# Kernel tuning notes

Measured on AMD Instinct MI355X. Metric: run time of the kernel, lower is better.

The kernel has to match this reference:

```python
import jax, jax.numpy as jnp
from jax import lax
import numpy as np

D_MODEL = 1024
BATCH = 16
SEQ = 256
DEPTH = 2
DEC_BATCH = 4
DEC_SEQ = 1024
PAST_LEN = 512

GRID_W = 64
N_BRANCH = 4
BR_W = D_MODEL // 4
CHUNK = 128
A_GROUPS = 4
A_GD = BR_W // A_GROUPS
RW_HD = 64
RW_HEADS = BR_W // RW_HD
DECAY_RANK = 64
ICL_RANK = 64
ATT_HD = 64
ATT_HEADS = BR_W // ATT_HD
ATT_KV_HEADS = 2
ATT_GROUP = ATT_HEADS // ATT_KV_HEADS
WINDOW = 128
ROPE_BASE = 10000.0
POOL_SIZES = (2, 4, 8, 16)
POOL_GD = BR_W // len(POOL_SIZES)
NORM_EPS = 1e-6
GN_EPS = 64e-5
NEG_INF = -1e30
IN_SIZES = (BR_W, BR_W, BR_W, BR_W, BR_W, DECAY_RANK, ICL_RANK, ATT_HEADS * ATT_HD, ATT_KV_HEADS * ATT_HD, ATT_KV_HEADS * ATT_HD, BR_W, N_BRANCH * BR_W, N_BRANCH * D_MODEL)
IN_W = sum(IN_SIZES)


def rmsnorm(x, g):
    xf = x.astype(jnp.float32)
    y = xf * lax.rsqrt(jnp.mean(xf * xf, axis=-1, keepdims=True) + NORM_EPS)
    return (y * g.astype(jnp.float32)).astype(x.dtype)


def split_in(p):
    cuts = [int(i) for i in np.cumsum(IN_SIZES)[:-1]]
    return jnp.split(p, cuts, axis=-1)


def chunk_mix(u, v, w_s, b_s):
    B, L, _ = u.shape
    nc = L // CHUNK
    vc = v.reshape(B, nc, CHUNK, A_GROUPS, A_GD)
    sv = jnp.einsum('gij,bcjgd->bcigd', w_s, vc) + b_s.T[None, None, :, :, None]
    return u * sv.reshape(B, L, BR_W)


def wkv_scan(s0, r, w, k, v, kk, a, reverse):
    xs = tuple(t.transpose(1, 0, 2, 3) for t in (r, w, k, v, kk, a))

    def step(S, inp):
        r_t, w_t, k_t, v_t, kk_t, a_t = inp
        sa = jnp.einsum('bhvk,bhk->bhv', S, kk_t)
        S = S * w_t[:, :, None, :] - sa[..., None] * (kk_t * a_t)[:, :, None, :] + v_t[..., None] * k_t[:, :, None, :]
        return S, jnp.einsum('bhvk,bhk->bhv', S, r_t)

    s_fin, o = lax.scan(step, s0.astype(jnp.float32), xs, reverse=reverse)
    return s_fin, o.transpose(1, 0, 2, 3)


def rwkv7_mix(r, k, v, wd, ad, s_init, lp):
    B, L, _ = r.shape
    heads = lambda t: t.astype(jnp.float32).reshape(B, L, RW_HEADS, RW_HD)
    r_h, k_h, v_h = heads(r), heads(k), heads(v)
    kk = heads(k * lp['rw_k_k'])
    kk = kk * lax.rsqrt(jnp.sum(kk * kk, axis=-1, keepdims=True) + 1e-12)
    k_a = lp['rw_k_a'].astype(jnp.float32).reshape(RW_HEADS, RW_HD)
    r_k = lp['rw_r_k'].astype(jnp.float32)
    wd_t = jnp.tanh(wd.astype(jnp.float32))
    adf = ad.astype(jnp.float32)
    o_sum = jnp.zeros_like(v_h)
    bonus = jnp.zeros_like(v_h)
    finals = []
    for d, rev in ((0, False), (1, True)):
        w_log = -jax.nn.softplus(-(lp['rw_w0'][d] + wd_t @ lp['rw_w_up'][d])) - 0.5
        decay = heads(jnp.exp(-jnp.exp(w_log)))
        a = heads(jax.nn.sigmoid(lp['rw_a0'][d] + adf @ lp['rw_a_up'][d]))
        k_d = k_h * (1.0 + (a - 1.0) * k_a)
        s_fin, o = wkv_scan(s_init[:, d], r_h, decay, k_d, v_h, kk, a, rev)
        o_sum = o_sum + o
        bonus = bonus + jnp.sum(r_h * k_d * r_k, axis=-1, keepdims=True) * v_h
        finals.append(s_fin)
    mu = jnp.mean(o_sum, axis=-1, keepdims=True)
    var = jnp.mean(jnp.square(o_sum - mu), axis=-1, keepdims=True)
    on = ((o_sum - mu) * lax.rsqrt(var + GN_EPS)).reshape(B, L, BR_W)
    y = on * lp['rw_ln_g'].astype(jnp.float32) + lp['rw_ln_b'].astype(jnp.float32) + bonus.reshape(B, L, BR_W)
    return y.astype(r.dtype), jnp.stack(finals, axis=1)


def sink_probs(s, sink):
    sk = sink.astype(jnp.float32).reshape(ATT_KV_HEADS, ATT_GROUP, 1)
    m = jnp.maximum(jnp.max(s, axis=-1), sk)
    p = jnp.exp(s - m[..., None])
    den = jnp.sum(p, axis=-1) + jnp.exp(sk - m)
    return p / den[..., None]


def rope_1d(x, pos):
    d = x.shape[-1]
    inv = ROPE_BASE ** (-jnp.arange(0, d, 2, dtype=jnp.float32) / d)
    ang = pos[:, None] * inv[None, :]
    cos, sin = jnp.cos(ang)[None, :, None, :], jnp.sin(ang)[None, :, None, :]
    x1, x2 = x[..., : d // 2], x[..., d // 2:]
    return jnp.concatenate([x1 * cos - x2 * sin, x2 * cos + x1 * sin], axis=-1)


def axial_rope(x):
    L = x.shape[1]
    rows = L // GRID_W
    row = jnp.repeat(jnp.arange(rows, dtype=jnp.float32), GRID_W)
    col = jnp.tile(jnp.arange(GRID_W, dtype=jnp.float32), rows)
    xf = x.astype(jnp.float32)
    half = x.shape[-1] // 2
    return jnp.concatenate([rope_1d(xf[..., :half], row), rope_1d(xf[..., half:], col)], axis=-1)


def ctx_attention(q, k, v, sink):
    B, L, _ = q.shape
    nb = L // CHUNK
    scale = ATT_HD ** -0.5
    qb = q.astype(jnp.float32).reshape(B, nb, CHUNK, ATT_KV_HEADS, ATT_GROUP, ATT_HD).transpose(1, 0, 2, 3, 4, 5)
    kf = k.astype(jnp.float32).reshape(B, L, ATT_KV_HEADS, ATT_HD)
    vf = v.astype(jnp.float32).reshape(B, L, ATT_KV_HEADS, ATT_HD)

    def blk(qi):
        s = jnp.einsum('bqhgd,bkhd->bhgqk', qi, kf) * scale
        return jnp.einsum('bhgqk,bkhd->bqhgd', sink_probs(s, sink), vf)

    o = lax.map(blk, qb)
    return o.transpose(1, 0, 2, 3, 4, 5).reshape(B, L, ATT_HEADS * ATT_HD).astype(q.dtype)


def latent_attention(q, k, v, ck, cv, sink):
    B, L, _ = q.shape
    nb = L // CHUNK
    scale = ATT_HD ** -0.5
    qh = axial_rope(q.reshape(B, L, ATT_HEADS, ATT_HD)).reshape(B, nb, CHUNK, ATT_KV_HEADS, ATT_GROUP, ATT_HD)
    kh = axial_rope(k.reshape(B, L, ATT_KV_HEADS, ATT_HD))
    vh = v.astype(jnp.float32).reshape(B, L, ATT_KV_HEADS, ATT_HD)

    def bands(t):
        tp = jnp.pad(t, ((0, 0), (CHUNK, CHUNK), (0, 0), (0, 0))).reshape(B, nb + 2, CHUNK, ATT_KV_HEADS, ATT_HD)
        return jnp.concatenate([tp[:, :-2], tp[:, 1:-1], tp[:, 2:]], axis=2)

    kb, vb = bands(kh), bands(vh)
    blk = jnp.arange(nb)[:, None] * CHUNK
    qpos = blk + jnp.arange(CHUNK)[None, :]
    kpos = blk - CHUNK + jnp.arange(3 * CHUNK)[None, :]
    valid = (jnp.abs(qpos[:, :, None] - kpos[:, None, :]) <= WINDOW) & (kpos[:, None, :] >= 0) & (kpos[:, None, :] < L)
    ckf, cvf = ck.astype(jnp.float32), cv.astype(jnp.float32)
    s_loc = jnp.einsum('bnqhgd,bnkhd->bnhgqk', qh, kb) * scale
    s_loc = jnp.where(valid[None, :, None, None], s_loc, NEG_INF)
    s_ctx = jnp.einsum('bnqhgd,bkhd->bnhgqk', qh, ckf) * scale
    p = sink_probs(jnp.concatenate([s_loc, s_ctx], axis=-1), sink)
    nl = 3 * CHUNK
    o = jnp.einsum('bnhgqk,bnkhd->bnqhgd', p[..., :nl], vb) + jnp.einsum('bnhgqk,bkhd->bnqhgd', p[..., nl:], cvf)
    return o.reshape(B, L, ATT_HEADS * ATT_HD).astype(q.dtype)


def pool_mix(p, pool_w, pool_scale):
    B, L, _ = p.shape
    pg = p.astype(jnp.float32).reshape(B, L, len(POOL_SIZES), POOL_GD)
    t = jnp.arange(L)
    outs = []
    for g, w in enumerate(POOL_SIZES):
        xg = pg[:, :, g]
        cs = jnp.concatenate([jnp.zeros((B, 1, POOL_GD), jnp.float32), jnp.cumsum(xg, axis=1)], axis=1)
        lo = jnp.clip(t - w // 2, 0, L)
        hi = jnp.clip(t - w // 2 + w, 0, L)
        mean = (cs[:, hi] - cs[:, lo]) / (hi - lo).astype(jnp.float32)[None, :, None]
        outs.append(mean - xg)
    d = jnp.stack(outs, axis=2)
    y = jnp.einsum('blgc,gcd->blgd', d, pool_w.astype(jnp.float32)).reshape(B, L, BR_W) * pool_scale.astype(jnp.float32)
    return y.astype(p.dtype)


def trunk_layer(x, cond, lp, ctx=None):
    B, L, _ = x.shape
    mod = jax.nn.silu(cond) @ lp['w_mod'] + lp['b_mod']
    shift, scale, gate = jnp.split(mod[:, None, :], 3, axis=-1)
    h = rmsnorm(x, lp['g_norm']) * (1 + scale) + shift
    (a_u, a_v, b_r, b_k, b_v, b_wd, b_ad, c_q, c_k, c_v, d_p, z, mg) = split_in(h @ lp['w_in'])
    y_a = chunk_mix(a_u, a_v, lp['w_s'], lp['b_s'])
    if ctx is None:
        s0 = jnp.zeros((B, 2, RW_HEADS, RW_HD, RW_HD), jnp.float32)
        y_c = ctx_attention(c_q, c_k, c_v, lp['att_sink'])
    else:
        ck, cv, s0 = ctx
        y_c = latent_attention(c_q, c_k, c_v, ck, cv, lp['att_sink'])
    y_b, s_fin = rwkv7_mix(b_r, b_k, b_v, b_wd, b_ad, s0, lp)
    y_d = pool_mix(d_p, lp['pool_w'], lp['pool_scale'])
    ys = jnp.stack([y_a, y_b, y_c, y_d], axis=2) * jax.nn.silu(z).reshape(B, L, N_BRANCH, BR_W)
    up = jnp.einsum('blnc,ncd->blnd', ys, lp['w_up'])
    merged = jnp.sum(jax.nn.sigmoid(mg.reshape(B, L, N_BRANCH, D_MODEL)) * up, axis=2)
    x = x + gate * (merged @ lp['w_o'])
    ctx_k = c_k.reshape(B, L, ATT_KV_HEADS, ATT_HD)
    ctx_v = c_v.reshape(B, L, ATT_KV_HEADS, ATT_HD)
    return x, ctx_k, ctx_v, s_fin.astype(x.dtype)


def setup_inputs(seed: int = 0) -> dict:
    key = jax.random.key(seed)
    ks = jax.random.split(key, 32)

    def nrm(k, shape, scale):
        return scale * jax.random.normal(k, shape, jnp.float32)

    D = D_MODEL
    NL = DEPTH
    return {
        'x_prompt': nrm(ks[0], (BATCH, SEQ, D), 1.0),
        'x_sample': nrm(ks[1], (DEC_BATCH, DEC_SEQ, D), 1.0),
        'cache_k': nrm(ks[2], (DEC_BATCH, NL, PAST_LEN, ATT_KV_HEADS, ATT_HD), 1.0),
        'cache_v': nrm(ks[3], (DEC_BATCH, NL, PAST_LEN, ATT_KV_HEADS, ATT_HD), 1.0),
        'state_rwkv': nrm(ks[4], (DEC_BATCH, NL, 2, RW_HEADS, RW_HD, RW_HD), 0.3),
        'c': nrm(ks[5], (DEC_BATCH, D), 1.0),
        'c_ctx': nrm(ks[6], (D,), 1.0),
        'w_mod': nrm(ks[7], (NL, D, 3 * D), 0.5 * D ** -0.5),
        'b_mod': nrm(ks[8], (NL, 3 * D), 0.01),
        'g_norm': 1.0 + nrm(ks[9], (NL, D), 0.05),
        'w_in': nrm(ks[10], (NL, D, IN_W), D ** -0.5),
        'w_s': nrm(ks[11], (NL, A_GROUPS, CHUNK, CHUNK), 0.5 * CHUNK ** -0.5),
        'b_s': 1.0 + nrm(ks[12], (NL, A_GROUPS, CHUNK), 0.02),
        'rw_w0': nrm(ks[13], (NL, 2, BR_W), 1.0),
        'rw_w_up': nrm(ks[14], (NL, 2, DECAY_RANK, BR_W), 0.5 * DECAY_RANK ** -0.5),
        'rw_a0': nrm(ks[15], (NL, 2, BR_W), 0.5),
        'rw_a_up': nrm(ks[16], (NL, 2, ICL_RANK, BR_W), 0.5 * ICL_RANK ** -0.5),
        'rw_k_k': 0.85 + nrm(ks[17], (NL, BR_W), 0.05),
        'rw_k_a': 1.0 + nrm(ks[18], (NL, BR_W), 0.05),
        'rw_r_k': nrm(ks[19], (NL, RW_HEADS, RW_HD), 0.1),
        'rw_ln_g': 1.0 + nrm(ks[20], (NL, BR_W), 0.05),
        'rw_ln_b': nrm(ks[21], (NL, BR_W), 0.01),
        'att_sink': nrm(ks[22], (NL, ATT_HEADS), 0.5),
        'pool_w': nrm(ks[23], (NL, len(POOL_SIZES), POOL_GD, POOL_GD), POOL_GD ** -0.5),
# ... rest of the reference not shown
```

## Files before the change

kernel.hip:

```cpp
#include <hip/hip_runtime.h>
#include <hip/hip_cooperative_groups.h>
#include <cstdio>
namespace cg = cooperative_groups;

typedef unsigned short bf16_t;
typedef short bf16x8 __attribute__((ext_vector_type(8)));
typedef short bf16x4 __attribute__((ext_vector_type(4)));
typedef float f32x4 __attribute__((ext_vector_type(4)));
typedef float f32x2 __attribute__((ext_vector_type(2)));
typedef unsigned u32x4 __attribute__((ext_vector_type(4)));
typedef unsigned u32x2 __attribute__((ext_vector_type(2)));

constexpr int NT = 8192, NTP = 4096, DM = 1024, INW = 7296, NA_COLS = 3200, PW = 2176;
constexpr int NTHREADS = 512;
constexpr int C_AU = 0, C_AV = 256, C_BR = 512, C_BK = 768, C_BV = 1024, C_WD = 1280, C_AD = 1344, C_CQ = 1408, C_CK = 1664, C_CV = 1792, C_DP = 1920;
constexpr size_t O_YP = 0, O_YS = 4194304, O_NK = 8388608, O_NV = 9437184, O_NS = 10485760;
constexpr size_t WS_WTIN = 0;
constexpr size_t WS_WTUP = WS_WTIN + (size_t)2 * INW * DM * 2;
constexpr size_t WS_WTO  = WS_WTUP + (size_t)2 * 4 * 1024 * 256 * 2;
constexpr size_t WS_MOD  = WS_WTO + (size_t)2 * 1024 * 1024 * 2;
constexpr size_t WS_ROPE = WS_MOD + (size_t)2 * 5 * 3072 * 4;
constexpr size_t WS_CTR  = WS_ROPE + 64 * 16 * 8;
constexpr size_t WS_H    = WS_CTR + 256;
constexpr size_t WS_P    = WS_H + (size_t)NT * DM * 2;
constexpr size_t WS_Z    = WS_P + (size_t)NT * PW * 4;
constexpr size_t WS_RECS = WS_Z + (size_t)NT * DM * 2;
constexpr size_t WS_RECD = WS_RECS + (size_t)NT * 4 * 192 * 4;
constexpr size_t WS_O    = WS_RECD + (size_t)2 * NT * 4 * 192 * 4;
constexpr size_t WS_BC   = WS_O + (size_t)2 * NT * 256 * 4;
constexpr size_t WS_YS   = WS_BC + (size_t)NT * 4 * 4;
constexpr size_t WS_END  = WS_YS + (size_t)NT * DM * 2;
constexpr size_t WS_MERGED = WS_P;
constexpr size_t RECD_STRIDE = (size_t)NT * 4 * 192;

constexpr int LDS_BYTES = 110592;

struct Params {
    const float* in[28];
    float* out;
    unsigned char* ws;
};

__device__ __forceinline__ int TID() { int t = threadIdx.x; asm volatile("" : "+v"(t)); return t; }
__device__ __forceinline__ unsigned cvt_pk_bf16(float lo, float hi) { unsigned r; asm volatile("v_cvt_pk_bf16_f32 %0, %1, %2" : "=v"(r) : "v"(lo), "v"(hi)); return r; }
__device__ __forceinline__ bf16_t f2bf(float f) { return (bf16_t)(cvt_pk_bf16(f, 0.f) & 0xffffu); }
__device__ __forceinline__ float bf2f(bf16_t b) { return __uint_as_float(((unsigned)b) << 16); }
__device__ __forceinline__ float wave_sum(float v) {
#pragma unroll
    for (int o = 32; o >= 1; o >>= 1) v += __shfl_xor(v, o);
    return v;
}
__device__ __forceinline__ float sigmoidf_(float x) { return 1.0f / (1.0f + __expf(-x)); }
__device__ __forceinline__ float siluf_(float x) { return x / (1.0f + __expf(-x)); }
template <int CTRL> __device__ __forceinline__ float dpp_f(float x) { return __int_as_float(__builtin_amdgcn_update_dpp(0, __float_as_int(x), CTRL, 0xF, 0xF, false)); }
__device__ __forceinline__ float row16_sum(float x) {
    x += dpp_f<0x128>(x); x += dpp_f<0x124>(x); x += dpp_f<0x122>(x); x += dpp_f<0x121>(x); return x;
}
__device__ __forceinline__ void seq_of(int tok, int& seqbase, int& L, int& pos) {
    if (tok < NTP) { seqbase = tok & ~255; L = 256; pos = tok & 255; }
    else { int t2 = tok - NTP; seqbase = NTP + (t2 & ~1023); L = 1024; pos = t2 & 1023; }
}
__device__ __forceinline__ int modrow_of(int tok) { return tok < NTP ? 0 : 1 + ((tok - NTP) >> 10); }

__device__ void conv_tile(const float* __restrict__ src, int N, bf16_t* __restrict__ dst, int K, int kt, int nt, float* tile) {
    const int tid = TID();
    { const int r = tid >> 4, c4 = (tid & 15) * 4;
#pragma unroll
      for (int i = 0; i < 2; ++i) { const int k = r + 32 * i; const f32x4 v = *(const f32x4*)(src + (size_t)(kt * 64 + k) * N + nt * 64 + c4);
          tile[k * 65 + c4 + 0] = v[0]; tile[k * 65 + c4 + 1] = v[1]; tile[k * 65 + c4 + 2] = v[2]; tile[k * 65 + c4 + 3] = v[3]; } }
    __syncthreads();
    { const int n = tid >> 3, kc = (tid & 7) * 8; u32x4 w;
      w[0] = cvt_pk_bf16(tile[(kc + 0) * 65 + n], tile[(kc + 1) * 65 + n]); w[1] = cvt_pk_bf16(tile[(kc + 2) * 65 + n], tile[(kc + 3) * 65 + n]);
      w[2] = cvt_pk_bf16(tile[(kc + 4) * 65 + n], tile[(kc + 5) * 65 + n]); w[3] = cvt_pk_bf16(tile[(kc + 6) * 65 + n], tile[(kc + 7) * 65 + n]);
      *(u32x4*)(dst + (size_t)(nt * 64 + n) * K + kt * 64 + kc) = w; }
    __syncthreads();
}

__device__ void mod_item(const Params& p, int l, int cc, float* lds) {
    const int tid = TID();
    float* sc = lds;
    float* red = lds + 5120;
    for (int i = tid; i < 5120; i += NTHREADS) { const int r = i >> 10, k = i & 1023; const float v = (r == 0) ? p.in[6][k] : p.in[5][(r - 1) * 1024 + k]; sc[i] = siluf_(v); }
    __syncthreads();
    const int kg = tid >> 5, c = tid & 31, col = cc * 32 + c;
    float a[5] = {0.f, 0.f, 0.f, 0.f, 0.f};
    const float* w = p.in[7] + (size_t)l * 1024 * 3072 + col;
    for (int k = kg * 64; k < kg * 64 + 64; ++k) { const float wv = w[(size_t)k * 3072];
#pragma unroll
        for (int r = 0; r < 5; ++r) a[r] += sc[r * 1024 + k] * wv; }
#pragma unroll
    for (int r = 0; r < 5; ++r) red[(kg * 5 + r) * 32 + c] = a[r];
    __syncthreads();
    if (tid < 160) { const int r = tid >> 5, c2 = tid & 31; float s = p.in[8][l * 3072 + cc * 32 + c2];
        for (int g = 0; g < 16; ++g) s += red[(g * 5 + r) * 32 + c2];
        ((float*)(p.ws + WS_MOD))[(l * 5 + r) * 3072 + cc * 32 + c2] = s; }
    __syncthreads();
}

__device__ void phase0(const Params& p, unsigned char* lds) {
    const int NCONV_IN = 2 * 16 * 114, NCONV_UP = 8 * 64, NCONV_O = 2 * 256, NMOD = 192;
    const int total = NCONV_IN + NCONV_UP + NCONV_O + NMOD + 1;
    for (int it = blockIdx.x; it < total; it += gridDim.x) {
        int i = it;
        if (i < NCONV_IN) { const int l = i / 1824, r = i % 1824, nt = r / 16, kt = r % 16;
            conv_tile(p.in[10] + (size_t)l * 1024 * INW, INW, (bf16_t*)(p.ws + WS_WTIN) + (size_t)l * INW * 1024, 1024, kt, nt, (float*)lds); continue; }
        i -= NCONV_IN;
        if (i < NCONV_UP) { const int mtx = i / 64, r = i % 64, nt = r / 4, kt = r % 4;
            conv_tile(p.in[25] + (size_t)mtx * 256 * 1024, 1024, (bf16_t*)(p.ws + WS_WTUP) + (size_t)mtx * 1024 * 256, 256, kt, nt, (float*)lds); continue; }
        i -= NCONV_UP;
        if (i < NCONV_O) { const int l = i / 256, r = i % 256, nt = r / 16, kt = r % 16;
            conv_tile(p.in[26] + (size_t)l * 1024 * 1024, 1024, (bf16_t*)(p.ws + WS_WTO) + (size_t)l * 1024 * 1024, 1024, kt, nt, (float*)lds); continue; }
        i -= NCONV_O;
        if (i < NMOD) { mod_item(p, i / 96, i % 96, (float*)lds); continue; }
        for (int e = TID(); e < 1024; e += NTHREADS) { const int pos = e >> 4, f = e & 15;
            const float inv = exp2f(-(float)f * (13.287712379549449f / 16.0f)); const float ang = (float)pos * inv;
            float sn, cs; sn = sinf(ang); cs = cosf(ang);
            ((f32x2*)(p.ws + WS_ROPE))[e] = (f32x2){cs, sn}; }
        if (TID() < 64) ((unsigned*)(p.ws + WS_CTR))[TID()] = 0u;
    }
}

__device__ __forceinline__ const float* xrow_ptr(const Params& p, int l, int row) {
    if (l == 0) return row < NTP ? p.in[0] + (size_t)row * DM : p.in[1] + (size_t)(row - NTP) * DM;
    return p.out + (size_t)row * DM;
}
__device__ void phaseA0(const Params& p, int l) {
    const int lane = TID() & 63, gw = blockIdx.x * 8 + (TID() >> 6), W = gridDim.x * 8;
    const float* g = p.in[9] + l * DM;
    bf16_t* H = (bf16_t*)(p.ws + WS_H);
    for (int row = gw; row < NT; row += W) {
        const float* x = xrow_ptr(p, l, row);
        f32x4 v[4]; float ss = 0.f;
#pragma unroll
        for (int i = 0; i < 4; ++i) { v[i] = *(const f32x4*)(x + i * 256 + lane * 4); ss += v[i][0] * v[i][0] + v[i][1] * v[i][1] + v[i][2] * v[i][2] + v[i][3] * v[i][3]; }
        ss = wave_sum(ss);
        const float rs = rsqrtf(ss * (1.0f / 1024.0f) + 1e-6f);
        const float* mod = (const float*)(p.ws + WS_MOD) + (size_t)(l * 5 + modrow_of(row)) * 3072;
#pragma unroll
        for (int i = 0; i < 4; ++i) { const int c = i * 256 + lane * 4;
            const f32x4 gg = *(const f32x4*)(g + c), sh = *(const f32x4*)(mod + c), scl = *(const f32x4*)(mod + 1024 + c);
            f32x4 h = v[i] * rs * gg * (1.0f + scl) + sh;
            u32x2 w; w[0] = cvt_pk_bf16(h[0], h[1]); w[1] = cvt_pk_bf16(h[2], h[3]);
            *(u32x2*)(H + (size_t)row * DM + c) = w; }
    }
}

template <int MT>
__device__ __forceinline__ void gemm_acc(const bf16_t* __restrict__ A, int lda, const bf16_t* __restrict__ B, int ldb, int K, f32x4 (&acc)[MT][4], unsigned char* lds) {
    constexpr int BM = MT * 64, LDT = 72, A_BYTES = BM * LDT * 2, B_BYTES = 128 * LDT * 2, BUF = A_BYTES + B_BYTES;
    const int tid = TID(), lane = tid & 63, wid = tid >> 6, wr = wid >> 1, wc = wid & 1, fr = lane & 15, fq = lane >> 4;
    u32x4 ra[MT], rb[2];
    const int srow = tid >> 3, skc = tid & 7;
    const bf16_t* Ag = A + (size_t)srow * lda + skc * 8;
    const bf16_t* Bg = B + (size_t)srow * ldb + skc * 8;
    const int soff = (srow * LDT + skc * 8) * 2;
    const int nt = K >> 6;
    __syncthreads();
#pragma unroll
    for (int i = 0; i < MT; ++i) ra[i] = *(const u32x4*)(Ag + (size_t)i * 64 * lda);
#pragma unroll
    for (int i = 0; i < 2; ++i) rb[i] = *(const u32x4*)(Bg + (size_t)i * 64 * ldb);
#pragma unroll
    for (int i = 0; i < MT; ++i) *(u32x4*)(lds + soff + i * 64 * LDT * 2) = ra[i];
#pragma unroll
    for (int i = 0; i < 2; ++i) *(u32x4*)(lds + A_BYTES + soff + i * 64 * LDT * 2) = rb[i];
    __syncthreads();
    const int aoff = ((wr * MT * 16 + fr) * LDT + fq * 8) * 2, boff = A_BYTES + ((wc * 64 + fr) * LDT + fq * 8) * 2;
    for (int t = 0; t < nt; ++t) {
        if (t + 1 < nt) {
#pragma unroll
            for (int i = 0; i < MT; ++i) ra[i] = *(const u32x4*)(Ag + (size_t)i * 64 * lda + (t + 1) * 64);
#pragma unroll
            for (int i = 0; i < 2; ++i) rb[i] = *(const u32x4*)(Bg + (size_t)i * 64 * ldb + (t + 1) * 64);
        }
        const unsigned char* base = lds + (t & 1) * BUF;
#pragma unroll
        for (int kk = 0; kk < 2; ++kk) {
            bf16x8 af[MT], bfr[4];
#pragma unroll
            for (int m = 0; m < MT; ++m) af[m] = *(const bf16x8*)(base + aoff + m * 16 * LDT * 2 + kk * 64);
#pragma unroll
            for (int n = 0; n < 4; ++n) bfr[n] = *(const bf16x8*)(base + boff + n * 16 * LDT * 2 + kk * 64);
#pragma unroll
            for (int m = 0; m < MT; ++m)
#pragma unroll
                for (int n = 0; n < 4; ++n) acc[m][n] = __builtin_amdgcn_mfma_f32_16x16x32_bf16(bfr[n], af[m], acc[m][n], 0, 0, 0);
        }
        if (t + 1 < nt) {
            unsigned char* nb = lds + ((t + 1) & 1) * BUF;
#pragma unroll
            for (int i = 0; i < MT; ++i) *(u32x4*)(nb + soff + i * 64 * LDT * 2) = ra[i];
#pragma unroll
            for (int i = 0; i < 2; ++i) *(u32x4*)(nb + A_BYTES + soff + i * 64 * LDT * 2) = rb[i];
        }
        __syncthreads();
    }
}
template <int MT> __device__ __forceinline__ void zero_acc(f32x4 (&acc)[MT][4]) {
#pragma unroll
    for (int m = 0; m < MT; ++m)
#pragma unroll
        for (int n = 0; n < 4; ++n) acc[m][n] = (f32x4){0.f, 0.f, 0.f, 0.f};
}

__device__ void phaseA(const Params& p, int l, unsigned char* lds) {
    const int tid = TID(), lane = tid & 63, wid = tid >> 6, wr = wid >> 1, wc = wid & 1, fr = lane & 15, fq = lane >> 4;
    const bf16_t* H = (const bf16_t*)(p.ws + WS_H);
    const bf16_t* Wt = (const bf16_t*)(p.ws + WS_WTIN) + (size_t)l * INW * 1024;
    float* P = (float*)(p.ws + WS_P);
    bf16_t* Z = (bf16_t*)(p.ws + WS_Z);
    const int NU = 32 * 25;
    for (int u = blockIdx.x; u < NU; u += gridDim.x) {
        const int pn = u / 32, pm = u % 32;
        f32x4 acc[4][4]; zero_acc<4>(acc);
        gemm_acc<4>(H + (size_t)pm * 256 * 1024, 1024, Wt + (size_t)pn * 128 * 1024, 1024, 1024, acc, lds);
        const int cbase = pn * 128 + wc * 64;
#pragma unroll
        for (int m = 0; m < 4; ++m) {
            const int row = pm * 256 + wr * 64 + m * 16 + fr;
#pragma unroll
            for (int n = 0; n < 4; ++n) {
                const int col = cbase + n * 16 + fq * 4;
                const f32x4 v = acc[m][n];
                if (cbase < PW) {
                    *(f32x4*)(P + (size_t)row * PW + col) = v;
                    if (cbase >= C_CK && cbase < C_DP && row < NTP) {
                        const int b = row >> 8, s = row & 255;
                        const size_t o = (cbase < C_CV ? O_NK : O_NV) + ((size_t)((b * 2 + l) * 256 + s)) * 128 + (col - (cbase < C_CV ? C_CK : C_CV));
                        *(f32x4*)(p.out + o) = v;
                    }
                } else {
                    u32x2 w; w[0] = cvt_pk_bf16(siluf_(v[0]), siluf_(v[1])); w[1] = cvt_pk_bf16(siluf_(v[2]), siluf_(v[3]));
                    *(u32x2*)(Z + (size_t)row * DM + (col - PW)) = w;
                }
            }
        }
    }
}

__device__ void phaseB0(const Params& p, int l, unsigned char* ldsb) {
    const int tid = TID(), lane = tid & 63, half = tid >> 8, c = tid & 255, h = c >> 6, j6 = c & 63;
    float* wdt = (float*)ldsb;
    float* adv = wdt + 1024;
    const float* P = (const float*)(p.ws + WS_P);
    float* recS = (float*)(p.ws + WS_RECS);
    float* recD = (float*)(p.ws + WS_RECD);
    float* BC = (float*)(p.ws + WS_BC);
    const float* w_up = p.in[14] + (size_t)l * 2 * 64 * 256;
    const float* a_up = p.in[16] + (size_t)l * 2 * 64 * 256;
    const float kkc = p.in[17][l * 256 + c], kac = p.in[18][l * 256 + c], rkc = p.in[19][l * 256 + c];
    float w0c[2], a0c[2];
    w0c[0] = p.in[13][(l * 2 + 0) * 256 + c]; w0c[1] = p.in[13][(l * 2 + 1) * 256 + c];
    a0c[0] = p.in[15][(l * 2 + 0) * 256 + c]; a0c[1] = p.in[15][(l * 2 + 1) * 256 + c];
    for (int it = blockIdx.x; it < NT / 16; it += gridDim.x) {
        const int tb = it * 16;
        __syncthreads();
#pragma unroll
        for (int i = 0; i < 4; ++i) { const int idx = tid + i * 512, tk = idx >> 7, j = idx & 127; const float v = P[(size_t)(tb + tk) * PW + C_WD + j];
            if (j < 64) wdt[tk * 64 + j] = tanhf(v); else adv[tk * 64 + j - 64] = v; }
        __syncthreads();
        float aw[2][8], aa[2][8];
#pragma unroll
        for (int i = 0; i < 8; ++i) { aw[0][i] = 0.f; aw[1][i] = 0.f; aa[0][i] = 0.f; aa[1][i] = 0.f; }
        for (int j = 0; j < 64; j += 4) {
            float wu[2][4], au[2][4];
#pragma unroll
            for (int jj = 0; jj < 4; ++jj) { wu[0][jj] = w_up[(size_t)(0 * 64 + j + jj) * 256 + c]; wu[1][jj] = w_up[(size_t)(1 * 64 + j + jj) * 256 + c];
                au[0][jj] = a_up[(size_t)(0 * 64 + j + jj) * 256 + c]; au[1][jj] = a_up[(size_t)(1 * 64 + j + jj) * 256 + c]; }
#pragma unroll
            for (int i = 0; i < 8; ++i) { const f32x4 wv = *(const f32x4*)(wdt + (half * 8 + i) * 64 + j), av = *(const f32x4*)(adv + (half * 8 + i) * 64 + j);
#pragma unroll
                for (int jj = 0; jj < 4; ++jj) { aw[0][i] += wv[jj] * wu[0][jj]; aw[1][i] += wv[jj] * wu[1][jj]; aa[0][i] += av[jj] * au[0][jj]; aa[1][i] += av[jj] * au[1][jj]; } }
        }
#pragma unroll
        for (int i = 0; i < 8; ++i) {
            const int tok = tb + half * 8 + i; int seqbase, L, pos; seq_of(tok, seqbase, L, pos);
            const float* pr = P + (size_t)tok * PW;
            const float r = pr[C_BR + c], k = pr[C_BK + c], v = pr[C_BV + c];
            const float kkr = k * kkc; const float ss = wave_sum(kkr * kkr); const float kk = kkr * rsqrtf(ss + 1e-12f);
            const size_t ridx = ((size_t)seqbase * 4 + (size_t)h * L + pos) * 192 + j6;
            recS[ridx] = r; recS[ridx + 64] = kk; recS[ridx + 128] = v;
            float bsum = 0.f;
#pragma unroll
            for (int d = 0; d < 2; ++d) {
                const float wl = w0c[d] + aw[d][i];
                const float nx = -wl; const float sp = fmaxf(nx, 0.f) + log1pf(expf(-fabsf(nx)));
                const float wlog = -sp - 0.5f; const float dec = expf(-expf(wlog));
                const float a = 1.0f / (1.0f + expf(-(a0c[d] + aa[d][i])));
                const float kd = k * (1.0f + (a - 1.0f) * kac);
                float* rd = recD + (size_t)d * RECD_STRIDE + ridx;
                rd[0] = dec; rd[64] = kk * a; rd[128] = kd;
                bsum += r * kd * rkc;
            }
            bsum = wave_sum(bsum);
            if (lane == 0) BC[tok * 4 + h] = bsum;
        }
    }
}

__device__ void scan_item(const Params& p, int l, int item, float* wl  ) {
    const int lane = TID() & 63, rl = lane >> 4, kl = lane & 15;
    int b, h, dir, rg, L, seqbase; bool sample;
    if (item < 512) { sample = true; rg = item & 15; const int q = item >> 4; dir = q & 1; h = (q >> 1) & 3; b = q >> 3; L = 1024; seqbase = NTP + b * 1024; }
    else { sample = false; const int idx = item - 512; rg = idx & 15; const int q = idx >> 4; dir = q & 1; h = (q >> 1) & 3; b = q >> 3; L = 256; seqbase = b * 256; }
    const int row = rg * 4 + rl;
    f32x4 S;
    const size_t sidx = ((size_t)(((b * 2 + l) * 2 + dir) * 4 + h)) * 4096 + row * 64 + kl * 4;
    if (sample) S = *(const f32x4*)(p.in[4] + sidx); else S = (f32x4){0.f, 0.f, 0.f, 0.f};
    const float* gS = (const float*)(p.ws + WS_RECS) + ((size_t)seqbase * 4 + (size_t)h * L) * 192;
    const float* gD = (const float*)(p.ws + WS_RECD) + (size_t)dir * RECD_STRIDE + ((size_t)seqbase * 4 + (size_t)h * L) * 192;
    float* O = (float*)(p.ws + WS_O) + (size_t)dir * NT * 256 + (size_t)seqbase * 256 + h * 64 + row;
    const int nch = L >> 2;
    f32x4 rA[6], rB[6];
    auto gl = [&](f32x4 (&r)[6], int c) {
        const int pos0 = dir ? (L - 4 * (c + 1)) : 4 * c;
        const float* s = gS + (size_t)pos0 * 192 + lane * 4; const float* d = gD + (size_t)pos0 * 192 + lane * 4;
#pragma unroll
        for (int i = 0; i < 3; ++i) { r[i] = *(const f32x4*)(s + i * 256); r[3 + i] = *(const f32x4*)(d + i * 256); }
    };
    auto st = [&](const f32x4 (&r)[6], float* buf) {
#pragma unroll
        for (int i = 0; i < 3; ++i) { *(f32x4*)(buf + i * 256 + lane * 4) = r[i]; *(f32x4*)(buf + 768 + i * 256 + lane * 4) = r[3 + i]; }
    };
    auto compute = [&](const float* buf, int c) {
        __builtin_amdgcn_wave_barrier();
#pragma unroll
        for (int s = 0; s < 4; ++s) {
            const int tc = dir ? 3 - s : s;
            const int pos = dir ? (L - 1 - (4 * c + s)) : (4 * c + s);
            const float* bs = buf + tc * 192; const float* bd = buf + 768 + tc * 192;
            const f32x4 r4 = *(const f32x4*)(bs + kl * 4), kk4 = *(const f32x4*)(bs + 64 + kl * 4);
            const float vv = bs[128 + row];
            const f32x4 w4 = *(const f32x4*)(bd + kl * 4), ka4 = *(const f32x4*)(bd + 64 + kl * 4), kd4 = *(const f32x4*)(bd + 128 + kl * 4);
            float sa = (S[0] * kk4[0] + S[1] * kk4[1]) + (S[2] * kk4[2] + S[3] * kk4[3]);
            sa = row16_sum(sa);
            S = S * w4 - sa * ka4 + vv * kd4;
            float o = (S[0] * r4[0] + S[1] * r4[1]) + (S[2] * r4[2] + S[3] * r4[3]);
            o = row16_sum(o);
            if (kl == 0) O[(size_t)pos * 256] = o;
        }
        __builtin_amdgcn_wave_barrier();
    };
    gl(rA, 0); gl(rB, 1);
    for (int c = 0; c < nch; c += 2) {
        st(rA, wl); if (c + 2 < nch) gl(rA, c + 2); compute(wl, c);
        st(rB, wl + 1536); if (c + 3 < nch) gl(rB, c + 3); compute(wl + 1536, c + 1);
    }
    if (!sample) *(f32x4*)(p.out + O_NS + sidx) = S;
}

__device__ __forceinline__ void stage_qk(const float* __restrict__ src, int stride, bf16_t* dst, bool rope, int pos0, float scale, const f32x2* __restrict__ rt) {
    const int tid = TID();
#pragma unroll
    for (int i = 0; i < 2; ++i) {
        const int task = tid + i * 512, row = task >> 3, half = (task >> 2) & 1, quad = task & 3;
        const float* s = src + (size_t)row * stride + half * 32 + quad * 4;
        f32x4 x1 = *(const f32x4*)s, x2 = *(const f32x4*)(s + 16);
        if (rope) { const int pos = pos0 + row; const int pi = half ? (pos & 63) : (pos >> 6);
#pragma unroll
            for (int j = 0; j < 4; ++j) { const f32x2 cs = rt[pi * 16 + quad * 4 + j]; const float a = x1[j], b = x2[j]; x1[j] = a * cs[0] - b * cs[1]; x2[j] = b * cs[0] + a * cs[1]; } }
        x1 *= scale; x2 *= scale;
        u32x2 w1, w2; w1[0] = cvt_pk_bf16(x1[0], x1[1]); w1[1] = cvt_pk_bf16(x1[2], x1[3]); w2[0] = cvt_pk_bf16(x2[0], x2[1]); w2[1] = cvt_pk_bf16(x2[2], x2[3]);
        *(u32x2*)(dst + row * 72 + half * 32 + quad * 4) = w1; *(u32x2*)(dst + row * 72 + half * 32 + 16 + quad * 4) = w2;
    }
}
__device__ __forceinline__ void stage_vt(const float* __restrict__ src, int stride, bf16_t* vt) {
    const int tid = TID();
#pragma unroll
    for (int i = 0; i < 4; ++i) { const int task = tid + i * 512, key = task >> 4, dq = task & 15;
        const f32x4 v = *(const f32x4*)(src + (size_t)key * stride + dq * 4);
#pragma unroll
        for (int j = 0; j < 4; ++j) vt[(dq * 4 + j) * 136 + key] = f2bf(v[j]); }
}
__device__ void attn_item(const Params& p, int l, int ai, unsigned char* lds) {
    const int tid = TID(), lane = tid & 63, wid = tid >> 6, fr = lane & 15, fq = lane >> 4;
    bf16_t* Qs = (bf16_t*)lds; bf16_t* Ks = Qs + 128 * 72; bf16_t* Vt = Ks + 128 * 72;
    const float* P = (const float*)(p.ws + WS_P);
    const bf16_t* Z = (const bf16_t*)(p.ws + WS_Z);
    bf16_t* YS = (bf16_t*)(p.ws + WS_YS);
    const f32x2* rt = (const f32x2*)(p.ws + WS_ROPE);
    bool sample; int b, head, qt, seqbase;
    if (ai < 128) { sample = true; b = ai >> 5; head = (ai >> 3) & 3; qt = ai & 7; seqbase = NTP + b * 1024; }
    else { const int j = ai - 128; sample = false; b = j >> 3; head = (j >> 1) & 3; qt = j & 1; seqbase = b * 256; }
    const int kh = head >> 1, qbase = seqbase + qt * 128;
    __syncthreads();
    stage_qk(P + (size_t)qbase * PW + C_CQ + head * 64, PW, Qs, sample, qt * 128, 0.125f, rt);
    __syncthreads();
    bf16x8 qf[2];
    qf[0] = *(const bf16x8*)(Qs + (wid * 16 + fr) * 72 + fq * 8); qf[1] = *(const bf16x8*)(Qs + (wid * 16 + fr) * 72 + 32 + fq * 8);
    float m = p.in[22][l * 4 + head], lsum = 1.0f;
    f32x4 oacc[4];
#pragma unroll
    for (int i = 0; i < 4; ++i) oacc[i] = (f32x4){0.f, 0.f, 0.f, 0.f};
    const int nkb = sample ? 7 : 2;
    const int qpos = qt * 128 + wid * 16 + fr;
    for (int kb = 0; kb < nkb; ++kb) {
        const float* ksrc; const float* vsrc; int stride; bool rope = false, mask = false; int kpos0 = 0;
        if (!sample) { ksrc = P + (size_t)(seqbase + kb * 128) * PW + C_CK + kh * 64; vsrc = ksrc + (C_CV - C_CK); stride = PW; }
        else if (kb < 3) { const int nbk = qt - 1 + kb; if (nbk < 0 || nbk >= 8) continue; kpos0 = nbk * 128;
            ksrc = P + (size_t)(seqbase + kpos0) * PW + C_CK + kh * 64; vsrc = ksrc + (C_CV - C_CK); stride = PW; rope = true; mask = (kb != 1); }
        else { const size_t o = ((size_t)((b * 2 + l) * 512 + (kb - 3) * 128) * 2 + kh) * 64; ksrc = p.in[2] + o; vsrc = p.in[3] + o; stride = 128; }
        __syncthreads();
        stage_qk(ksrc, stride, Ks, rope, kpos0, 1.0f, rt);
        stage_vt(vsrc, stride, Vt);
        __syncthreads();
#pragma unroll
        for (int sb = 0; sb < 4; ++sb) {
            f32x4 s0 = (f32x4){0.f, 0.f, 0.f, 0.f}, s1 = s0;
#pragma unroll
            for (int dh = 0; dh < 2; ++dh) {
                const bf16x8 k0 = *(const bf16x8*)(Ks + (sb * 32 + fr) * 72 + dh * 32 + fq * 8), k1 = *(const bf16x8*)(Ks + (sb * 32 + 16 + fr) * 72 + dh * 32 + fq * 8);
                s0 = __builtin_amdgcn_mfma_f32_16x16x32_bf16(k0, qf[dh], s0, 0, 0, 0);
                s1 = __builtin_amdgcn_mfma_f32_16x16x32_bf16(k1, qf[dh], s1, 0, 0, 0);
            }
            if (mask) {
#pragma unroll
                for (int j = 0; j < 4; ++j) { const int k0p = kpos0 + sb * 32 + fq * 4 + j, k1p = k0p + 16; int d0 = qpos - k0p, d1 = qpos - k1p; d0 = d0 < 0 ? -d0 : d0; d1 = d1 < 0 ? -d1 : d1;
                    if (d0 > 128) s0[j] = -1e30f; if (d1 > 128) s1[j] = -1e30f; }
            }
            float mx = fmaxf(fmaxf(fmaxf(s0[0], s0[1]), fmaxf(s0[2], s0[3])), fmaxf(fmaxf(s1[0], s1[1]), fmaxf(s1[2], s1[3])));
            mx = fmaxf(mx, __shfl_xor(mx, 16)); mx = fmaxf(mx, __shfl_xor(mx, 32));
            const float mn = fmaxf(m, mx), alpha = __expf(m - mn);
            float rs = 0.f;
#pragma unroll
            for (int j = 0; j < 4; ++j) { s0[j] = __expf(s0[j] - mn); s1[j] = __expf(s1[j] - mn); rs += s0[j] + s1[j]; }
            rs += __shfl_xor(rs, 16); rs += __shfl_xor(rs, 32);
            lsum = lsum * alpha + rs; m = mn;
            u32x4 pw; pw[0] = cvt_pk_bf16(s0[0], s0[1]); pw[1] = cvt_pk_bf16(s0[2], s0[3]); pw[2] = cvt_pk_bf16(s1[0], s1[1]); pw[3] = cvt_pk_bf16(s1[2], s1[3]);
            bf16x8 pf; __builtin_memcpy(&pf, &pw, 16);
#pragma unroll
            for (int dt = 0; dt < 4; ++dt) {
                const bf16_t* vp = Vt + (dt * 16 + fr) * 136 + sb * 32 + fq * 4;
                u32x4 vw; const u32x2 va = *(const u32x2*)vp, vb = *(const u32x2*)(vp + 16); vw[0] = va[0]; vw[1] = va[1]; vw[2] = vb[0]; vw[3] = vb[1];
                bf16x8 vf; __builtin_memcpy(&vf, &vw, 16);
                oacc[dt] = oacc[dt] * alpha;
                oacc[dt] = __builtin_amdgcn_mfma_f32_16x16x32_bf16(vf, pf, oacc[dt], 0, 0, 0);
            }
        }
    }
    const float inv = 1.0f / lsum;
    const size_t t = (size_t)(qbase + wid * 16 + fr);
#pragma unroll
    for (int dt = 0; dt < 4; ++dt) {
        const int col = 512 + head * 64 + dt * 16 + fq * 4;
        const bf16x4 z = *(const bf16x4*)(Z + t * DM + col);
        u32x2 w; w[0] = cvt_pk_bf16(oacc[dt][0] * inv * bf2f((bf16_t)z[0]), oacc[dt][1] * inv * bf2f((bf16_t)z[1]));
        w[1] = cvt_pk_bf16(oacc[dt][2] * inv * bf2f((bf16_t)z[2]), oacc[dt][3] * inv * bf2f((bf16_t)z[3]));
        *(u32x2*)(YS + t * DM + col) = w;
    }
}

__device__ void chunk_item(const Params& p, int l, int ci, unsigned char* ldsb) {
    const int tid = TID(), d = tid & 63, ig = tid >> 6;
    const int chunk = ci >> 2, g = ci & 3, base = chunk * 128;
    float* ws = (float*)ldsb;
    float* vt = ws + 128 * 128;
    const float* P = (const float*)(p.ws + WS_P);
    const bf16_t* Z = (const bf16_t*)(p.ws + WS_Z);
    bf16_t* YS = (bf16_t*)(p.ws + WS_YS);
    const float* wsrc = p.in[11] + (size_t)(l * 4 + g) * 128 * 128;
    __syncthreads();
#pragma unroll
    for (int i = 0; i < 8; ++i) { const int idx = tid + i * 512; *(f32x4*)(ws + idx * 4) = *(const f32x4*)(wsrc + idx * 4); }
#pragma unroll
    for (int i = 0; i < 4; ++i) { const int idx = tid + i * 512, j = idx >> 4, d4 = (idx & 15) * 4; *(f32x4*)(vt + j * 64 + d4) = *(const f32x4*)(P + (size_t)(base + j) * PW + C_AV + g * 64 + d4); }
    __syncthreads();
    float acc[16];
#pragma unroll
    for (int ii = 0; ii < 16; ++ii) acc[ii] = 0.f;
    for (int j = 0; j < 128; j += 4) {
        const float v0 = vt[(j + 0) * 64 + d], v1 = vt[(j + 1) * 64 + d], v2 = vt[(j + 2) * 64 + d], v3 = vt[(j + 3) * 64 + d];
#pragma unroll
        for (int ii = 0; ii < 16; ++ii) { const f32x4 w4 = *(const f32x4*)(ws + (ig * 16 + ii) * 128 + j); acc[ii] += (w4[0] * v0 + w4[1] * v1) + (w4[2] * v2 + w4[3] * v3); }
    }
    const float* bs = p.in[12] + (l * 4 + g) * 128;
#pragma unroll
    for (int ii = 0; ii < 16; ++ii) { const int i = ig * 16 + ii; const size_t t = base + i;
        const float u = P[t * PW + C_AU + g * 64 + d];
        const float y = u * (acc[ii] + bs[i]);
        YS[t * DM + g * 64 + d] = f2bf(y * bf2f(Z[t * DM + g * 64 + d])); }
}

__device__ void pool_item(const Params& p, int l, int pi, unsigned char* ldsb) {
    const int tid = TID(), half = tid >> 8, ch = tid & 255, g = ch >> 6;
    const int tb = pi * 32; int seqbase, L, pos0; seq_of(tb, seqbase, L, pos0);
    float* pt = (float*)ldsb;
    float* dl = pt + 48 * 256;
    const float* P = (const float*)(p.ws + WS_P);
    const bf16_t* Z = (const bf16_t*)(p.ws + WS_Z);
    bf16_t* YS = (bf16_t*)(p.ws + WS_YS);
    __syncthreads();
#pragma unroll
    for (int i = 0; i < 6; ++i) { const int idx = tid + i * 512, rr = idx >> 6, c4 = (idx & 63) * 4; const int pos = pos0 - 8 + rr;
        f32x4 v = (f32x4){0.f, 0.f, 0.f, 0.f};
        if (pos >= 0 && pos < L) v = *(const f32x4*)(P + (size_t)(seqbase + pos) * PW + C_DP + c4);
        *(f32x4*)(pt + rr * 256 + c4) = v; }
    __syncthreads();
    const int w = 2 << g;
    for (int i = 0; i < 16; ++i) { const int tk = half * 16 + i, pos = pos0 + tk;
        int lo = pos - (w >> 1), hi = lo + w; lo = lo < 0 ? 0 : lo; hi = hi > L ? L : hi;
        float s = 0.f;
        for (int q = lo; q < hi; ++q) s += pt[(q - pos0 + 8) * 256 + ch];
        dl[tk * 256 + ch] = s / (float)(hi - lo) - pt[(tk + 8) * 256 + ch]; }
    __syncthreads();
    float acc[16];
#pragma unroll
    for (int i = 0; i < 16; ++i) acc[i] = 0.f;
    const float* pw = p.in[23] + (size_t)(l * 4 + g) * 64 * 64 + (ch & 63);
    for (int c = 0; c < 64; c += 4) {
        const float w0 = pw[(c + 0) * 64], w1 = pw[(c + 1) * 64], w2 = pw[(c + 2) * 64], w3 = pw[(c + 3) * 64];
#pragma unroll
        for (int i = 0; i < 16; ++i) { const f32x4 dv = *(const f32x4*)(dl + (half * 16 + i) * 256 + g * 64 + c); acc[i] += (dv[0] * w0 + dv[1] * w1) + (dv[2] * w2 + dv[3] * w3); }
    }
    const float sc = p.in[24][l * 256 + ch];
#pragma unroll
    for (int i = 0; i < 16; ++i) { const size_t t = tb + half * 16 + i;
        YS[t * DM + 768 + ch] = f2bf(acc[i] * sc * bf2f(Z[t * DM + 768 + ch])); }
}

__device__ void phaseB1(const Params& p, int l, unsigned char* lds) {
    const int tid = TID(), wid = tid >> 6;
    float* wl = (float*)lds + wid * 3072;
    if (wid < 2) { for (int it = blockIdx.x * 2 + wid; it < 512; it += gridDim.x * 2) scan_item(p, l, it, wl); }
    else if (wid != 4 && wid != 5) { const int pw = (wid < 4) ? wid - 2 : wid - 4;
        for (int it = blockIdx.x * 4 + pw; it < 2048; it += gridDim.x * 4) scan_item(p, l, 512 + it, wl); }
    __syncthreads();
    __shared__ int s_item;
    unsigned* ctr = (unsigned*)(p.ws + WS_CTR) + l;
    for (;;) {
        if (tid == 0) s_item = (int)atomicAdd(ctr, 1u);
        __syncthreads();
        const int item = s_item;
        __syncthreads();
        if (item >= 768) break;
        if (item < 256) attn_item(p, l, item, lds);
        else if (item < 512) chunk_item(p, l, item - 256, lds);
        else pool_item(p, l, item - 512, lds);
    }
}

__device__ void phaseB2(const Params& p, int l) {
    const int lane = TID() & 63, gw = blockIdx.x * 8 + (TID() >> 6), W = gridDim.x * 8;
    const float* O = (const float*)(p.ws + WS_O);
    const float* P = (const float*)(p.ws + WS_P);
    const float* BC = (const float*)(p.ws + WS_BC);
    const bf16_t* Z = (const bf16_t*)(p.ws + WS_Z);
    bf16_t* YS = (bf16_t*)(p.ws + WS_YS);
    for (int it = gw; it < NT * 4; it += W) {
        const int tok = it >> 2, h = it & 3, c = h * 64 + lane;
        const float o = O[(size_t)tok * 256 + c] + O[(size_t)NT * 256 + (size_t)tok * 256 + c];
        const float mu = wave_sum(o) * (1.0f / 64.0f);
        const float dlt = o - mu;
        const float var = wave_sum(dlt * dlt) * (1.0f / 64.0f);
        const float on = dlt * rsqrtf(var + 64e-5f);
        const float y = on * p.in[20][l * 256 + c] + p.in[21][l * 256 + c] + BC[tok * 4 + h] * P[(size_t)tok * PW + C_BV + c];
        YS[(size_t)tok * DM + 256 + c] = f2bf(y * bf2f(Z[(size_t)tok * DM + 256 + c]));
    }
}

__device__ void phaseC(const Params& p, int l, unsigned char* lds) {
    const int tid = TID(), lane = tid & 63, wid = tid >> 6, wr = wid >> 1, wc = wid & 1, fr = lane & 15, fq = lane >> 4;
    const bf16_t* H = (const bf16_t*)(p.ws + WS_H);
    const bf16_t* YS = (const bf16_t*)(p.ws + WS_YS);
    const bf16_t* Wt = (const bf16_t*)(p.ws + WS_WTIN) + (size_t)l * INW * 1024 + (size_t)NA_COLS * 1024;
    const bf16_t* Wu = (const bf16_t*)(p.ws + WS_WTUP) + (size_t)l * 4 * 1024 * 256;
    bf16_t* MG = (bf16_t*)(p.ws + WS_MERGED);
    const int NU = 64 * 8;
    for (int u = blockIdx.x; u < NU; u += gridDim.x) {
        const int pn = u / 64, pm = u % 64;
        f32x4 mg[2][4]; zero_acc<2>(mg);
#pragma unroll 1
        for (int n = 0; n < 4; ++n) {
            f32x4 a1[2][4]; zero_acc<2>(a1);
            gemm_acc<2>(H + (size_t)pm * 128 * 1024, 1024, Wt + (size_t)(n * 1024 + pn * 128) * 1024, 1024, 1024, a1, lds);
#pragma unroll
            for (int m = 0; m < 2; ++m)
#pragma unroll
                for (int q = 0; q < 4; ++q)
#pragma unroll
                    for (int j = 0; j < 4; ++j) a1[m][q][j] = sigmoidf_(a1[m][q][j]);
            f32x4 a2[2][4]; zero_acc<2>(a2);
            gemm_acc<2>(YS + (size_t)pm * 128 * 1024 + n * 256, 1024, Wu + (size_t)(n * 1024 + pn * 128) * 256, 256, 256, a2, lds);
#pragma unroll
            for (int m = 0; m < 2; ++m)
#pragma unroll
                for (int q = 0; q < 4; ++q) mg[m][q] += a1[m][q] * a2[m][q];
        }
#pragma unroll
        for (int m = 0; m < 2; ++m) { const size_t row = (size_t)pm * 128 + wr * 32 + m * 16 + fr;
#pragma unroll
            for (int q = 0; q < 4; ++q) { const int col = pn * 128 + wc * 64 + q * 16 + fq * 4;
                u32x2 w; w[0] = cvt_pk_bf16(mg[m][q][0], mg[m][q][1]); w[1] = cvt_pk_bf16(mg[m][q][2], mg[m][q][3]);
                *(u32x2*)(MG + row * DM + col) = w; } }
    }
}

__device__ void phaseD(const Params& p, int l, unsigned char* lds) {
    const int tid = TID(), lane = tid & 63, wid = tid >> 6, wr = wid >> 1, wc = wid & 1, fr = lane & 15, fq = lane >> 4;
    const bf16_t* MG = (const bf16_t*)(p.ws + WS_MERGED);
    const bf16_t* Wo = (const bf16_t*)(p.ws + WS_WTO) + (size_t)l * 1024 * 1024;
    const int NU = 64 * 8;
    for (int u = blockIdx.x; u < NU; u += gridDim.x) {
        const int pn = u / 64, pm = u % 64;
        f32x4 acc[2][4]; zero_acc<2>(acc);
        gemm_acc<2>(MG + (size_t)pm * 128 * 1024, 1024, Wo + (size_t)pn * 128 * 1024, 1024, 1024, acc, lds);
#pragma unroll
        for (int m = 0; m < 2; ++m) { const int row = pm * 128 + wr * 32 + m * 16 + fr;
            const float* xr = xrow_ptr(p, l, row);
            const float* gate = (const float*)(p.ws + WS_MOD) + (size_t)(l * 5 + modrow_of(row)) * 3072 + 2048;
#pragma unroll
            for (int q = 0; q < 4; ++q) { const int col = pn * 128 + wc * 64 + q * 16 + fq * 4;
                const f32x4 xo = *(const f32x4*)(xr + col), gt = *(const f32x4*)(gate + col);
                *(f32x4*)(p.out + (size_t)row * DM + col) = xo + gt * acc[m][q]; } }
    }
}

__device__ void phaseF(const Params& p) {
    const int lane = TID() & 63, gw = blockIdx.x * 8 + (TID() >> 6), W = gridDim.x * 8;
    const float* g = p.in[27];
    for (int row = gw; row < NT; row += W) {
        float* x = p.out + (size_t)row * DM;
        f32x4 v[4]; float ss = 0.f;
#pragma unroll
        for (int i = 0; i < 4; ++i) { v[i] = *(const f32x4*)(x + i * 256 + lane * 4); ss += v[i][0] * v[i][0] + v[i][1] * v[i][1] + v[i][2] * v[i][2] + v[i][3] * v[i][3]; }
        ss = wave_sum(ss);
        const float rs = rsqrtf(ss * (1.0f / 1024.0f) + 1e-6f);
#pragma unroll
        for (int i = 0; i < 4; ++i) { const int c = i * 256 + lane * 4; *(f32x4*)(x + c) = v[i] * rs * *(const f32x4*)(g + c); }
    }
}

__global__ void __launch_bounds__(NTHREADS) fwd_megakernel(Params p) {
    extern __shared__ __attribute__((aligned(16))) unsigned char lds[];
    cg::grid_group grid = cg::this_grid();
    phase0(p, lds);
    grid.sync();
#pragma unroll 1
    for (int l = 0; l < 2; ++l) {
        phaseA0(p, l);
        grid.sync();
        phaseA(p, l, lds);
        grid.sync();
        phaseB0(p, l, lds);
        grid.sync();
        phaseB1(p, l, lds);
        grid.sync();
        phaseB2(p, l);
        grid.sync();
        phaseC(p, l, lds);
        grid.sync();
        phaseD(p, l, lds);
        grid.sync();
    }
    phaseF(p);
}

extern "C" void kernel_launch(void* const* d_in, const int* in_sizes, int n_in, void* d_out, int out_size, void* d_ws, size_t ws_size, hipStream_t stream) {
    static int grid_blocks = 0;
    if (!grid_blocks) {
        int dev = 0, cus = 0, per_cu = 0;
        hipGetDevice(&dev);
        hipDeviceGetAttribute(&cus, hipDeviceAttributeMultiprocessorCount, dev);
        hipFuncSetAttribute((const void*)fwd_megakernel, hipFuncAttributeMaxDynamicSharedMemorySize, LDS_BYTES);
        hipOccupancyMaxActiveBlocksPerMultiprocessor(&per_cu, (const void*)fwd_megakernel, NTHREADS, LDS_BYTES);
        if (per_cu < 1) { fprintf(stderr, "occupancy query returned %d\n", per_cu); per_cu = 1; }
        if (per_cu > 1) per_cu = 1;
        grid_blocks = cus * per_cu;
        if (ws_size < WS_END) fprintf(stderr, "workspace too small: %zu < %zu\n", ws_size, (size_t)WS_END);
    }
    Params p{};
    for (int i = 0; i < 28; ++i) p.in[i] = (const float*)d_in[i];
    p.out = (float*)d_out; p.ws = (unsigned char*)d_ws;
    void* args[] = {&p};
    hipError_t e = hipLaunchCooperativeKernel((const void*)fwd_megakernel, dim3(grid_blocks), dim3(NTHREADS), args, LDS_BYTES, stream);
    if (e != hipSuccess) fprintf(stderr, "cooperative launch failed: %s (grid %d)\n", hipGetErrorString(e), grid_blocks);
}
```

Measured before the change: 1.917 ms.

## Replace cooperative grid.sync with hierarchical per-XCD atomic barrier

Swaps the cooperative-groups grid.sync calls between phases for a custom two-level barrier. Blocks first arrive on a counter for their own XCD, and the last arrival on each XCD then joins a top-level counter shared across XCDs. The aim is to cut global-atomic contention and barrier latency on the multi-XCD MI355X. It also adds a timeout escape, a workspace region that is memset before each launch, and DUP compile-time switches that re-run individual phases for timing experiments (off by default). The barrier relies on relaxed atomics plus explicit fences, so there is some risk to memory-ordering correctness.

After: 1.632 ms. 14.9% less time.

```diff
diff --git a/kernel.hip b/kernel.hip
--- a/kernel.hip
+++ b/kernel.hip
@@ -21,7 +21,8 @@
 constexpr size_t WS_MOD  = WS_WTO + (size_t)2 * 1024 * 1024 * 2;
 constexpr size_t WS_ROPE = WS_MOD + (size_t)2 * 5 * 3072 * 4;
 constexpr size_t WS_CTR  = WS_ROPE + 64 * 16 * 8;
-constexpr size_t WS_H    = WS_CTR + 256;
+constexpr size_t WS_BAR  = WS_CTR + 256;
+constexpr size_t WS_H    = WS_BAR + 3456 * 4;
 constexpr size_t WS_P    = WS_H + (size_t)NT * DM * 2;
 constexpr size_t WS_Z    = WS_P + (size_t)NT * PW * 4;
 constexpr size_t WS_RECS = WS_Z + (size_t)NT * DM * 2;
@@ -33,7 +34,11 @@
 constexpr size_t WS_MERGED = WS_P;
 constexpr size_t RECD_STRIDE = (size_t)NT * 4 * 192;
 
-constexpr int LDS_BYTES = 110592;
+constexpr int LDS_MAIN = 110592;
+constexpr int LDS_BYTES = LDS_MAIN + 16;
+#ifndef DUP
+#define DUP 0
+#endif
 
 struct Params {
     const float* in[28];
@@ -61,6 +66,69 @@
     else { int t2 = tok - NTP; seqbase = NTP + (t2 & ~1023); L = 1024; pos = t2 & 1023; }
 }
 __device__ __forceinline__ int modrow_of(int tok) { return tok < NTP ? 0 : 1 + ((tok - NTP) >> 10); }
+
+
+#define XB_TMO      128
+#define XB_XCNT(j)  (256  + 64 * (j))
+#define XB_XSUB(j)  (1280 + 64 * (j))
+#define XB_XGEN(j)  (2304 + 64 * (j))
+#define XB_TOP      3328
+#define XB_TOPGEN   3392
+#define XCD_BAR_WORDS 3456
+#define XB_SPIN_CAP (1u << 18)
+#define LAS __attribute__((address_space(3)))
+__device__ __forceinline__ unsigned xb_ld(unsigned* p)              { return __hip_atomic_load(p, __ATOMIC_RELAXED, __HIP_MEMORY_SCOPE_AGENT); }
+__device__ __forceinline__ unsigned xb_add(unsigned* p, unsigned v) { return __hip_atomic_fetch_add(p, v, __ATOMIC_RELAXED, __HIP_MEMORY_SCOPE_AGENT); }
+__device__ __forceinline__ unsigned xb_xcc_id() { return (unsigned)__builtin_amdgcn_s_getreg((3 << 11) | 20) & 0xFu; }
+#define XB_SPIN(cond, bar) do { unsigned _sp = 0; while (cond) { __builtin_amdgcn_s_sleep(1); \
+    if ((++_sp & 255u) == 0u) { if (xb_ld(&(bar)[XB_TMO])) break; if (_sp > XB_SPIN_CAP) { atomicAdd(&(bar)[XB_TMO], 1u); break; } } } } while (0)
+struct XcdBarrier { unsigned* bar; unsigned x; volatile LAS unsigned* st; };
+__device__ __forceinline__ XcdBarrier xcd_barrier_post(unsigned* bar, volatile LAS unsigned* st) {
+    XcdBarrier b; b.bar = bar; b.x = xb_xcc_id(); b.st = st;
+    if (threadIdx.x == 0) (void)xb_add(&bar[XB_XCNT(b.x)], 1u);
+    return b;
+}
+__device__ __forceinline__ void xcd_barrier_complete(unsigned* bar, unsigned x, unsigned& nloc, unsigned& nx) {
+    const unsigned G = gridDim.x * gridDim.y * gridDim.z;
+    unsigned sum, cnt, mine, sp = 0u;
+    for (;;) {
+        sum = 0u; cnt = 0u; mine = 0u;
+#pragma unroll
+        for (unsigned j = 0; j < 16; ++j) { const unsigned c = xb_ld(&bar[XB_XCNT(j)]); sum += c; cnt += (c > 0u) ? 1u : 0u; mine = (j == x) ? c : mine; }
+        if (sum == G) break;
+        __builtin_amdgcn_s_sleep(1);
+        if ((++sp & 255u) == 0u) { if (xb_ld(&bar[XB_TMO])) break; if (sp > XB_SPIN_CAP) { atomicAdd(&bar[XB_TMO], 1u); break; } }
+    }
+    nloc = mine > 0u ? mine : 1u; nx = cnt > 0u ? cnt : 1u;
+}
+__device__ __forceinline__ void xcd_barrier(const XcdBarrier& b) {
+    asm volatile("s_waitcnt vmcnt(0)" ::: "memory");
+    __syncthreads();
+    if (threadIdx.x == 0) {
+        unsigned* bar = b.bar;
+        __builtin_amdgcn_s_waitcnt(0);
+        unsigned nloc = b.st[0], nx = b.st[1];
+        if (nloc == 0u) { xcd_barrier_complete(bar, b.x, nloc, nx); b.st[0] = nloc; b.st[1] = nx; }
+        const unsigned old = xb_add(&bar[XB_XSUB(b.x)], 1u);
+        const unsigned gen = old / nloc;
+        if (old + 1u == (gen + 1u) * nloc) {
+            __builtin_amdgcn_fence(__ATOMIC_RELEASE, "agent");
+            asm volatile("s_waitcnt vmcnt(0)" ::: "memory");
+            const unsigned og = xb_add(&bar[XB_TOP], 1u);
+            const unsigned tg = og / nx;
+            if (og + 1u == (tg + 1u) * nx) xb_add(&bar[XB_TOPGEN], 1u);
+            else XB_SPIN(xb_ld(&bar[XB_TOPGEN]) == tg, bar);
+            __builtin_amdgcn_fence(__ATOMIC_ACQUIRE, "agent");
+            xb_add(&bar[XB_XGEN(b.x)], 1u);
+            asm volatile("s_waitcnt vmcnt(0)" ::: "memory");
+        } else {
+            XB_SPIN(xb_ld(&bar[XB_XGEN(b.x)]) == gen, bar);
+            __builtin_amdgcn_fence(__ATOMIC_ACQUIRE, "agent");
+            asm volatile("s_waitcnt vmcnt(0)" ::: "memory");
+        }
+    }
+    __syncthreads();
+}
 
 __device__ void conv_tile(const float* __restrict__ src, int N, bf16_t* __restrict__ dst, int K, int kt, int nt, float* tile) {
     const int tid = TID();
@@ -518,7 +586,7 @@
         YS[t * DM + 768 + ch] = f2bf(acc[i] * sc * bf2f(Z[t * DM + 768 + ch])); }
 }
 
-__device__ void phaseB1(const Params& p, int l, unsigned char* lds) {
+__device__ void phaseB1(const Params& p, int l, unsigned char* lds, int slot = 0) {
     const int tid = TID(), wid = tid >> 6;
     float* wl = (float*)lds + wid * 3072;
     if (wid < 2) { for (int it = blockIdx.x * 2 + wid; it < 512; it += gridDim.x * 2) scan_item(p, l, it, wl); }
@@ -526,7 +594,7 @@
         for (int it = blockIdx.x * 4 + pw; it < 2048; it += gridDim.x * 4) scan_item(p, l, 512 + it, wl); }
     __syncthreads();
     __shared__ int s_item;
-    unsigned* ctr = (unsigned*)(p.ws + WS_CTR) + l;
+    unsigned* ctr = (unsigned*)(p.ws + WS_CTR) + l + 2 * slot;
     for (;;) {
         if (tid == 0) s_item = (int)atomicAdd(ctr, 1u);
         __syncthreads();
@@ -633,24 +701,48 @@
 __global__ void __launch_bounds__(NTHREADS) fwd_megakernel(Params p) {
     extern __shared__ __attribute__((aligned(16))) unsigned char lds[];
     cg::grid_group grid = cg::this_grid();
+    volatile LAS unsigned* st = (volatile LAS unsigned*)(lds + LDS_MAIN);
+    if (threadIdx.x < 2) st[threadIdx.x] = 0u;
+    __syncthreads();
+    const XcdBarrier xb = xcd_barrier_post((unsigned*)(p.ws + WS_BAR), st);
     phase0(p, lds);
     grid.sync();
+#define GSYNC() xcd_barrier(xb)
 #pragma unroll 1
     for (int l = 0; l < 2; ++l) {
         phaseA0(p, l);
-        grid.sync();
+        GSYNC();
         phaseA(p, l, lds);
-        grid.sync();
+        GSYNC();
+#if DUP == 1
+        phaseA(p, l, lds);
+        GSYNC();
+#endif
         phaseB0(p, l, lds);
-        grid.sync();
+        GSYNC();
+#if DUP == 2
+        phaseB0(p, l, lds);
+        GSYNC();
+#endif
         phaseB1(p, l, lds);
-        grid.sync();
+        GSYNC();
+#if DUP == 3
+        phaseB1(p, l, lds, 1);
+        GSYNC();
+#endif
         phaseB2(p, l);
-        grid.sync();
+        GSYNC();
         phaseC(p, l, lds);
-        grid.sync();
+        GSYNC();
+#if DUP == 4
+        phaseC(p, l, lds);
+        GSYNC();
+#endif
+#if DUP == 5
+        for (int r = 0; r < 8; ++r) GSYNC();
+#endif
         phaseD(p, l, lds);
-        grid.sync();
+        GSYNC();
     }
     phaseF(p);
 }
@@ -671,6 +763,7 @@
     Params p{};
     for (int i = 0; i < 28; ++i) p.in[i] = (const float*)d_in[i];
     p.out = (float*)d_out; p.ws = (unsigned char*)d_ws;
+    hipMemsetAsync((char*)d_ws + WS_BAR, 0, 3456 * 4, stream);
     void* args[] = {&p};
     hipError_t e = hipLaunchCooperativeKernel((const void*)fwd_megakernel, dim3(grid_blocks), dim3(NTHREADS), args, LDS_BYTES, stream);
     if (e != hipSuccess) fprintf(stderr, "cooperative launch failed: %s (grid %d)\n", hipGetErrorString(e), grid_blocks);
```
